# Optimization experiments

Measured on AMD Instinct MI355X. Metric: run time of the kernel, lower is better.

The kernel has to match this reference:

```python
import jax, jax.numpy as jnp
from jax import lax

D_MODEL = 1024
BATCH = 8
SEQ = 2048
DEPTH = 1
DEC_BATCH = 128
DEC_SEQ = 4

A_HEAD = 64
A_HEADS = 8
A_WIDTH = A_HEADS * A_HEAD
A_RANK_W = 64
A_RANK_A = 64
A_RANK_G = 128
A_PROJ = 3 * A_WIDTH + A_RANK_W + A_RANK_A + A_RANK_G
A_LNX_EPS = 64e-5
B_HEADS = 4
B_HEAD = 128
B_WIDTH = B_HEADS * B_HEAD
CONV_K = 4
CONV_CH = 3 * B_WIDTH
B_PROJ = CONV_CH + 2 * B_HEADS + B_WIDTH
DELTA_CHUNK = 64
GATE_COLS = 2 * D_MODEL
IN_COLS = A_PROJ + B_PROJ + GATE_COLS
D_FF = 2816
RMS_EPS = 1e-6


F32 = jnp.float32


def _rms(x, w):
    x32 = x.astype(F32)
    y = x32 * lax.rsqrt(jnp.mean(x32 * x32, axis=-1, keepdims=True) + RMS_EPS) * w.astype(F32)
    return y.astype(x.dtype)


def _swiglu(x, wg, wu, wd):
    return (jax.nn.silu(x @ wg) * (x @ wu)) @ wd


def _l2norm(t):
    return t * lax.rsqrt(jnp.sum(t * t, axis=-1, keepdims=True) + 1e-6)


def _rwkv7(pa, s_shift, s_state, mu, w0, w2, a0, a2, g2, k_k, k_a, r_k, lnx_w, lnx_b):
    Bn, T, _ = pa.shape
    pa32 = pa.astype(F32)
    prev = jnp.concatenate([s_shift.astype(F32)[:, None], pa32[:, :-1]], axis=1)
    pm = pa32 + (prev - pa32) * mu.astype(F32)
    splits = (A_WIDTH, A_WIDTH + A_RANK_W, 2 * A_WIDTH + A_RANK_W,
              3 * A_WIDTH + A_RANK_W, 3 * A_WIDTH + A_RANK_W + A_RANK_A)
    r, wd, k, v, ad, gd = jnp.split(pm, splits, axis=-1)
    w_log = -jax.nn.softplus(-(w0.astype(F32) + jnp.tanh(wd) @ w2.astype(F32))) - 0.5
    decay = jnp.exp(-jnp.exp(w_log))
    a = jax.nn.sigmoid(a0.astype(F32) + ad @ a2.astype(F32))
    g = jax.nn.sigmoid(gd) @ g2.astype(F32)
    hs = lambda t: t.reshape(Bn, T, A_HEADS, A_HEAD)
    kk = hs(k * k_k.astype(F32))
    kk = kk / jnp.maximum(jnp.sqrt(jnp.sum(kk * kk, axis=-1, keepdims=True)), 1e-12)
    k = k * (1.0 + (a - 1.0) * k_a.astype(F32))
    r_h, k_h, v_h, a_h, d_h = hs(r), hs(k), hs(v), hs(a), hs(decay)

    def step(S, inp):
        r_t, d_t, k_t, v_t, kk_t, a_t = inp
        sa = jnp.einsum('bhvk,bhk->bhv', S, -kk_t)
        S = (S * d_t[:, :, None, :] + sa[..., None] * (kk_t * a_t)[:, :, None, :]
             + v_t[..., None] * k_t[:, :, None, :])
        return S, jnp.einsum('bhvk,bhk->bhv', S, r_t)

    xs = tuple(jnp.moveaxis(t, 1, 0) for t in (r_h, d_h, k_h, v_h, kk, a_h))
    S_fin, o = lax.scan(step, s_state.astype(F32), xs)
    o = jnp.moveaxis(o, 0, 1)
    mean = jnp.mean(o, axis=-1, keepdims=True)
    var = jnp.mean(jnp.square(o - mean), axis=-1, keepdims=True)
    o = ((o - mean) * lax.rsqrt(var + A_LNX_EPS)).reshape(Bn, T, A_WIDTH) * lnx_w.astype(F32) + lnx_b.astype(F32)
    bonus = jnp.sum(r_h * k_h * r_k.astype(F32), axis=-1, keepdims=True) * v_h
    o = (o + bonus.reshape(Bn, T, A_WIDTH)) * g
    return o, S_fin, pa32[:, -1]


def _chunked_gated_delta(q, k, v, beta, g, S0):
    Bn, T, H, DK = q.shape
    DV = v.shape[-1]
    C = min(DELTA_CHUNK, T)
    n = -(-T // C)
    pad = n * C - T

    def blk(t):
        t = jnp.pad(t, [(0, 0), (0, pad)] + [(0, 0)] * (t.ndim - 2))
        t = t.reshape((Bn, n, C) + t.shape[2:])
        return jnp.moveaxis(t, 3, 1)

    q, k, v, beta, g = blk(q), blk(k), blk(v), blk(beta), blk(g)
    gc = jnp.cumsum(g, axis=-1)
    idx = jnp.arange(C)
    incl = idx[:, None] >= idx[None, :]
    strict = idx[:, None] > idx[None, :]
    diff = gc[..., :, None] - gc[..., None, :]
    decay_mat = jnp.where(incl, jnp.exp(jnp.where(incl, diff, 0.0)), 0.0)
    kb = k * beta[..., None]
    A = jnp.where(strict, jnp.einsum('bhnik,bhnjk->bhnij', kb, k) * decay_mat, 0.0)
    M = A + jnp.eye(C, dtype=A.dtype)
    rhs = jnp.concatenate([v * beta[..., None], kb * jnp.exp(gc)[..., None]], axis=-1)
    sol = lax.linalg.triangular_solve(M, rhs, left_side=True, lower=True, unit_diagonal=True)
    u_c, w_c = sol[..., :DV], sol[..., DV:]
    qk = jnp.einsum('bhnik,bhnjk->bhnij', q, k) * decay_mat
    q_dec = q * jnp.exp(gc)[..., None]
    k_dec = k * jnp.exp(gc[..., -1:] - gc)[..., None]
    g_last = jnp.exp(gc[..., -1])

    def step(S, inp):
        u_t, w_t, qk_t, qd_t, kd_t, gl_t = inp
        v_new = u_t - jnp.einsum('bhck,bhkv->bhcv', w_t, S)
        o = jnp.einsum('bhck,bhkv->bhcv', qd_t, S) + jnp.einsum('bhij,bhjv->bhiv', qk_t, v_new)
        S = S * gl_t[..., None, None] + jnp.einsum('bhck,bhcv->bhkv', kd_t, v_new)
        return S, o

    xs = tuple(jnp.moveaxis(t, 2, 0) for t in (u_c, w_c, qk, q_dec, k_dec, g_last))
    S_fin, o = lax.scan(step, S0, xs)
    o = jnp.transpose(o, (1, 0, 3, 2, 4)).reshape(Bn, n * C, H, DV)[:, :T]
    return o, S_fin


def _gated_delta_branch(pb, s_conv, s_state, conv_w, A_log, dt_bias, norm_w):
    Bn, T, _ = pb.shape
    pb = pb.astype(F32)
    qkv = pb[..., :CONV_CH]
    a_in = pb[..., CONV_CH:CONV_CH + B_HEADS]
    b_in = pb[..., CONV_CH + B_HEADS:CONV_CH + 2 * B_HEADS]
    z = pb[..., CONV_CH + 2 * B_HEADS:]
    xp = jnp.concatenate([s_conv.astype(F32), qkv], axis=1)
    cw = conv_w.astype(F32)
    conv = sum(xp[:, i:i + T] * cw[i] for i in range(CONV_K))
    conv = jax.nn.silu(conv)
    new_conv = xp[:, T:]
    q, k, v = jnp.split(conv, 3, axis=-1)
    hs = lambda t: t.reshape(Bn, T, B_HEADS, B_HEAD)
    q = _l2norm(hs(q)) * (B_HEAD ** -0.5)
    k = _l2norm(hs(k))
    v = hs(v)
    beta = jax.nn.sigmoid(b_in)
    g = -jnp.exp(A_log.astype(F32)) * jax.nn.softplus(a_in + dt_bias.astype(F32))
    o, S_fin = _chunked_gated_delta(q, k, v, beta, g, s_state.astype(F32))
    o = o * lax.rsqrt(jnp.mean(o * o, axis=-1, keepdims=True) + RMS_EPS) * norm_w.astype(F32)
    o = o * jax.nn.silu(hs(z))
    return o.reshape(Bn, T, B_WIDTH), S_fin, new_conv


def _layer(x, s_rwkv, s_shift, s_delta, s_conv,
           ffn1_norm, ffn1_w_gate, ffn1_w_up, ffn1_w_down, mix_norm, w_in,
           rwkv_mu, rwkv_w0, rwkv_w2, rwkv_a0, rwkv_a2, rwkv_g2, rwkv_k_k, rwkv_k_a, rwkv_r_k,
           rwkv_lnx_w, rwkv_lnx_b, gdn_conv_w, gdn_A_log, gdn_dt_bias, gdn_norm_w,
           proj_a, proj_b, w_out, ffn2_norm, ffn2_w_gate, ffn2_w_up, ffn2_w_down):
    dt = x.dtype
    h = x + 0.5 * _swiglu(_rms(x, ffn1_norm), ffn1_w_gate, ffn1_w_up, ffn1_w_down)
    u = _rms(h, mix_norm)
    P = u @ w_in
    pa = P[..., :A_PROJ]
    pb = P[..., A_PROJ:A_PROJ + B_PROJ]
    gate_a = P[..., A_PROJ + B_PROJ:A_PROJ + B_PROJ + D_MODEL]
    gate_b = P[..., A_PROJ + B_PROJ + D_MODEL:]
    oa, rwkv_new, shift_new = _rwkv7(pa, s_shift, s_rwkv, rwkv_mu, rwkv_w0, rwkv_w2, rwkv_a0, rwkv_a2,
                                     rwkv_g2, rwkv_k_k, rwkv_k_a, rwkv_r_k, rwkv_lnx_w, rwkv_lnx_b)
    ob, delta_new, conv_new = _gated_delta_branch(pb, s_conv, s_delta, gdn_conv_w, gdn_A_log,
                                                  gdn_dt_bias, gdn_norm_w)
    merged = (jax.nn.sigmoid(gate_a) * (oa.astype(dt) @ proj_a)
              + jax.nn.sigmoid(gate_b) * (ob.astype(dt) @ proj_b))
    h = h + merged @ w_out
    h = h + 0.5 * _swiglu(_rms(h, ffn2_norm), ffn2_w_gate, ffn2_w_up, ffn2_w_down)
    return h, rwkv_new, shift_new, delta_new, conv_new


def setup_inputs(seed: int = 0) -> dict:
    key = jax.random.key(seed)
    ks = iter(jax.random.split(key, 48))
    L, D = DEPTH, D_MODEL

    def nrm(shape, scale):
        return jax.random.normal(next(ks), shape, F32) * scale

    inp = {}
    inp['x_prompt'] = nrm((BATCH, SEQ, D), 1.0)
    inp['x_sample'] = nrm((DEC_BATCH, DEC_SEQ, D), 1.0)
    inp['state_rwkv'] = nrm((L, DEC_BATCH, A_HEADS, A_HEAD, A_HEAD), 0.5)
    inp['state_rwkv_shift'] = nrm((L, DEC_BATCH, A_PROJ), 1.0)
    inp['state_delta'] = nrm((L, DEC_BATCH, B_HEADS, B_HEAD, B_HEAD), 0.1)
    inp['state_conv'] = nrm((L, DEC_BATCH, CONV_K - 1, CONV_CH), 1.0)
    inp['ffn1_norm'] = 1.0 + nrm((L, D), 0.05)
    inp['ffn1_w_gate'] = nrm((L, D, D_FF), D ** -0.5)
    inp['ffn1_w_up'] = nrm((L, D, D_FF), D ** -0.5)
    inp['ffn1_w_down'] = nrm((L, D_FF, D), D_FF ** -0.5)
    inp['mix_norm'] = 1.0 + nrm((L, D), 0.05)
    inp['w_in'] = nrm((L, D, IN_COLS), D ** -0.5)
    inp['rwkv_mu'] = jax.random.uniform(next(ks), (L, A_PROJ), F32)
    inp['rwkv_w0'] = -0.5 + nrm((L, A_WIDTH), 0.5)
    inp['rwkv_w2'] = nrm((L, A_RANK_W, A_WIDTH), A_RANK_W ** -0.5)
    inp['rwkv_a0'] = nrm((L, A_WIDTH), 0.1)
    inp['rwkv_a2'] = nrm((L, A_RANK_A, A_WIDTH), A_RANK_A ** -0.5)
    inp['rwkv_g2'] = nrm((L, A_RANK_G, A_WIDTH), A_RANK_G ** -0.5)
    inp['rwkv_k_k'] = 0.85 + nrm((L, A_WIDTH), 0.05)
    inp['rwkv_k_a'] = 1.0 + nrm((L, A_WIDTH), 0.05)
    inp['rwkv_r_k'] = nrm((L, A_HEADS, A_HEAD), 0.1)
    inp['rwkv_lnx_w'] = 1.0 + nrm((L, A_WIDTH), 0.05)
    inp['rwkv_lnx_b'] = nrm((L, A_WIDTH), 0.01)
    inp['gdn_conv_w'] = nrm((L, CONV_K, CONV_CH), CONV_K ** -0.5)
    inp['gdn_A_log'] = jnp.log(jax.random.uniform(next(ks), (L, B_HEADS), F32, 1.0, 16.0))
    inp['gdn_dt_bias'] = nrm((L, B_HEADS), 0.1)
    inp['gdn_norm_w'] = 1.0 + nrm((L, B_HEAD), 0.05)
    inp['proj_a'] = nrm((L, A_WIDTH, D), A_WIDTH ** -0.5)
    inp['proj_b'] = nrm((L, B_WIDTH, D), B_WIDTH ** -0.5)
    inp['w_out'] = nrm((L, D, D), D ** -0.5)
    inp['ffn2_norm'] = 1.0 + nrm((L, D), 0.05)
    inp['ffn2_w_gate'] = nrm((L, D, D_FF), D ** -0.5)
    inp['ffn2_w_up'] = nrm((L, D, D_FF), D ** -0.5)
    inp['ffn2_w_down'] = nrm((L, D_FF, D), D_FF ** -0.5)
    inp['final_norm'] = 1.0 + nrm((D,), 0.05)
    return inp


def reference(x_prompt, x_sample, state_rwkv, state_rwkv_shift, state_delta, state_conv,
              ffn1_norm, ffn1_w_gate, ffn1_w_up, ffn1_w_down, mix_norm, w_in,
              rwkv_mu, rwkv_w0, rwkv_w2, rwkv_a0, rwkv_a2, rwkv_g2, rwkv_k_k, rwkv_k_a, rwkv_r_k,
              rwkv_lnx_w, rwkv_lnx_b, gdn_conv_w, gdn_A_log, gdn_dt_bias, gdn_norm_w,
              proj_a, proj_b, w_out, ffn2_norm, ffn2_w_gate, ffn2_w_up, ffn2_w_down, final_norm):
# ... rest of the reference not shown
```

## Files before the change

kernel.hip:

```cpp
#include <hip/hip_runtime.h>
#include <cstdio>
#include <cstdint>

#ifndef MK_N_LAUNCHES
#define MK_N_LAUNCHES 1
#endif

#ifndef PROBE_SCAN2
#define PROBE_SCAN2 0
#endif
#ifndef PROBE_MODE
#define PROBE_MODE 0
#endif
#ifndef PROBE_LREP
#define PROBE_LREP -1
#endif
#ifndef PROBE_NX
#define PROBE_NX 4
#endif
#ifndef PROBE_REP
#define PROBE_REP -1
#endif
#define LAS __attribute__((address_space(3)))
#define GAS __attribute__((address_space(1)))
// ... 27 lines not shown
constexpr size_t WS_WAB = WS_BON + (size_t)M * 128;
constexpr size_t WS_W2T = WS_WAB + 32768;
constexpr size_t WS_A2T = WS_W2T + 65536;
constexpr size_t WS_G2T = WS_A2T + 65536;
static_assert(WS_G2T + 131072 <= 8 * MiB, "small arrays");
constexpr size_t WS_A = 8 * MiB;
constexpr size_t WS_WPT = 41 * MiB, WS_WOUTT = 43 * MiB;
constexpr size_t WS_W2UP = 45 * MiB;
constexpr size_t WS_W2DN = 56 * MiB;
constexpr size_t WS_B = 62 * MiB;
constexpr size_t WS_HID = WS_B;
constexpr size_t WS_PAQ = WS_B;
constexpr size_t WS_Z = WS_PAQ + (size_t)M * PAQ_W * 2;
constexpr size_t WS_GT = WS_Z + (size_t)M * Z_W * 2;
constexpr size_t WS_MRG = WS_B;
constexpr size_t WS_END = WS_GT + (size_t)M * GT_P * 2;
static_assert(WS_END <= 256 * MiB, "workspace map");
static_assert(WS_A + (size_t)M * D * 2 <= WS_WPT, "region A");
constexpr size_t DO_W1UP = O_DELTA_S * 4;
constexpr size_t DO_W1DN = DO_W1UP + (size_t)5632 * 1024 * 2;
constexpr size_t DO_WIN = O_RWKV_S * 4;
static_assert(DO_W1DN + (size_t)1024 * 2816 * 2 <= O_CONV_S * 4 && DO_WIN + (size_t)NIN * 1024 * 2 <= O_SHIFT_S * 4, "d_out scratch");

constexpr int NWAVES = 8, NTHREADS = 512;
constexpr int RING_BYTES = 131072, LDSCTL_OFF = RING_BYTES, MISC_OFF = LDSCTL_OFF + 320, LDS_BYTES = 147456;

__device__ __forceinline__ unsigned pkh(float lo, float hi) { f16x2 v; v.x = (_Float16)lo; v.y = (_Float16)hi; return __builtin_bit_cast(unsigned, v); }
__device__ __forceinline__ f32x2 unpk(unsigned u) { f16x2 v = __builtin_bit_cast(f16x2, u); f32x2 r; r.x = (float)v.x; r.y = (float)v.y; return r; }
__device__ __forceinline__ f32x4 unpk4(u32x2 u) { f32x2 a = unpk(u.x), b = unpk(u.y); return (f32x4){a.x, a.y, b.x, b.y}; }
__device__ __forceinline__ float h2f(h16 v) { return (float)__builtin_bit_cast(_Float16, v); }
__device__ __forceinline__ h2 bc2(float x) { const _Float16 h = (_Float16)x; return (h2){h, h}; }
__device__ __forceinline__ h2 u2h(unsigned u) { return __builtin_bit_cast(h2, u); }
__device__ __forceinline__ float fexp(float x) { return __builtin_amdgcn_exp2f(x * 1.44269504089f); }
__device__ __forceinline__ float frcp(float x) { return __builtin_amdgcn_rcpf(x); }
__device__ __forceinline__ float fsigmoid(float x) { return frcp(1.0f + fexp(-x)); }
// ... 76 lines not shown
            for (int m = 0; m < 4; ++m) {
                const int row = row0 + ai * HALF + m * 16; const float s = rs(row);
#pragma unroll
                for (int bj = 0; bj < 2; ++bj) {
                    f32x4 a = acc[ai][bj][m][0] * s, b = acc[ai][bj][m][1] * s;
                    if (u.pn >= 15) {
#pragma unroll
                        for (int i = 0; i < 4; ++i) { a[i] = fmaxf(fsigmoid(a[i]), 1e-7f); b[i] = fmaxf(fsigmoid(b[i]), 1e-7f); }
                    }
                    u32x4 w; w.x = pkh(a.x, a.y); w.y = pkh(a.z, a.w); w.z = pkh(b.x, b.y); w.w = pkh(b.z, b.w);
                    *(u32x4*)(base + (size_t)row * ld + col0 + bj * HALF) = w;
                }
            }
    }
};
struct EpiResid {
    static constexpr bool PERM = false, MID = false;
    const float* base0; const float* base1; int split_row;
    float* out; h16* outh; float* ssq; float alpha;
    __device__ __forceinline__ void operator()(const f32x4 (&acc)[2][2][4][2], const Unit& u, int wr, int wc, int fr, int fq) const {
        const int row0 = u.pm * BM + wr * 64 + fr, col0 = u.pn * BM + wc * 32 + 4 * fq;
#pragma unroll
        for (int ai = 0; ai < 2; ++ai)
#pragma unroll
            for (int m = 0; m < 4; ++m) {
                const int row = row0 + ai * HALF + m * 16;
                const float* bp = (row < split_row) ? base0 + (size_t)row * D : base1 + (size_t)(row - split_row) * D;
                float s = 0.f;
#pragma unroll
                for (int bj = 0; bj < 2; ++bj)
#pragma unroll
                    for (int n = 0; n < 2; ++n) {
                        const int col = col0 + bj * HALF + n * 16;
                        const f32x4 bv = *(const f32x4*)(bp + col); const f32x4 o = bv + acc[ai][bj][m][n] * alpha;
                        *(f32x4*)(out + (size_t)row * D + col) = o;
                        if (outh) { u32x2 w; w.x = pkh(o.x, o.y); w.y = pkh(o.z, o.w); *(u32x2*)(outh + (size_t)row * D + col) = w; }
                        s += (o.x * o.x + o.y * o.y) + (o.z * o.z + o.w * o.w);
                    }
                s += __shfl_xor(s, 16); s += __shfl_xor(s, 32);
                if (fq == 0) ssq[(size_t)row * 16 + u.pn * 4 + wc] = s;
            }
    }
};
struct EpiMerge {
    static constexpr bool PERM = true, MID = true;
    const h16* gt; h16* O; int mid_t;
    __device__ __forceinline__ void mid(f32x4 (&acc)[2][2][4][2], const Unit& u, int wr, int wc, int fr, int fq) const {
        asm volatile("" : "+v"(fr), "+v"(fq));
        const int row0 = u.pm * BM + wr * 64 + fr, col0 = u.pn * BM + wc * 32 + 8 * fq;
#pragma unroll
        for (int ai = 0; ai < 2; ++ai)
// ... 119 lines not shown
#undef PG8_KBODY
#undef PG8_SA
#undef PG8_SB
#undef PG8_STAGE
#undef PG8_LDA
#undef PG8_LDB
#undef PG8_MMA
#undef PG8_WAIT_V
#undef PG8_WAIT_L
#undef PG8_BAR
#undef PG8_SCHED
}
}

struct SResid {
    const float* base; float* out; h16* outh; float* ssq; float alpha;
    __device__ __forceinline__ void operator()(f32x4 sa, f32x4 sb, int row, int col, int pc, int t) const {
        const f32x4 bv = *(const f32x4*)(base + (size_t)row * D + col); const f32x4 o = bv + (sa + sb) * alpha;
        *(f32x4*)(out + (size_t)row * D + col) = o;
        if (outh) { u32x2 w; w.x = pkh(o.x, o.y); w.y = pkh(o.z, o.w); *(u32x2*)(outh + (size_t)row * D + col) = w; }
        float s = (o.x * o.x + o.y * o.y) + (o.z * o.z + o.w * o.w);
        s = row_sum16(s);
        if ((t & 15) == 0) ssq[(size_t)row * 16 + pc] = s;
    }
};
struct SMerge {
    const h16* gt; h16* O;
    __device__ __forceinline__ void operator()(f32x4 sa, f32x4 sb, int row, int col, int pc, int t) const {
        const f32x4 ga = unpk4(*(const u32x2*)(gt + (size_t)row * GT_P + col)), gb = unpk4(*(const u32x2*)(gt + (size_t)row * GT_P + 1024 + col));
        const f32x4 o = ga * sa + gb * sb;
        u32x2 w; w.x = pkh(o.x, o.y); w.y = pkh(o.z, o.w); *(u32x2*)(O + (size_t)row * D + col) = w;
    }
};
template <class SE>
// ... 151 lines not shown
        f32x4 v[4][4];
#pragma unroll
        for (int r = 0; r < 4; ++r) { const int m = m0 + r * NGW; if (m < M) { const float* xrow = (m < MP) ? a->in[0] + (size_t)m * D : a->in[1] + (size_t)(m - MP) * D; const f32x4* xr = (const f32x4*)xrow + F.lane;
#pragma unroll
            for (int j = 0; j < 4; ++j) v[r][j] = xr[64 * j]; } }
#pragma unroll
        for (int r = 0; r < 4; ++r) { const int m = m0 + r * NGW; if (m < M) { u32x2* o8 = (u32x2*)(xh + (size_t)m * D) + F.lane; float s = 0.f;
#pragma unroll
            for (int j = 0; j < 4; ++j) { const f32x4 t = v[r][j]; s += (t.x * t.x + t.y * t.y) + (t.z * t.z + t.w * t.w); u32x2 w; w.x = pkh(t.x, t.y); w.y = pkh(t.z, t.w); o8[64 * j] = w; }
            s = wave_sum(s);
            if (F.lane == 0) ssq0[(size_t)m * 16] = s; } }
    }
}

__device__ __forceinline__ void ab_gemv(KArgs a, Frame& F) {
    const h16* hh = (const h16*)(a->ws + WS_A); const h16* wab = (const h16*)(a->ws + WS_WAB); float* ab = (float*)(a->ws + WS_AB);
    pg8::RowScale rs{(const float*)(a->ws + WS_SSQ1), 16};
    const int gw = F.bx * NWAVES + F.wave, NGW = F.G * NWAVES, n = F.lane & 15, q = F.lane >> 4;
    for (int tile = gw; tile < M / 16; tile += NGW) {
        const h16* ap = hh + (size_t)(tile * 16 + n) * D + 8 * q; const h16* bp = wab + (size_t)n * D + 8 * q;
        f32x4 acc0 = (f32x4){0.f, 0.f, 0.f, 0.f}, acc1 = acc0;
#pragma unroll 8
        for (int st = 0; st < 32; st += 2) {
            const f16x8 a0 = *(const f16x8*)(ap + 32 * st), b0 = *(const f16x8*)(bp + 32 * st), a1 = *(const f16x8*)(ap + 32 * st + 32), b1 = *(const f16x8*)(bp + 32 * st + 32);
            acc0 = __builtin_amdgcn_mfma_f32_16x16x32_f16(a0, b0, acc0, 0, 0, 0); acc1 = __builtin_amdgcn_mfma_f32_16x16x32_f16(a1, b1, acc1, 0, 0, 0);
        }
        if (n < 8) {
#pragma unroll
            for (int i = 0; i < 4; ++i) { const int row = tile * 16 + 4 * q + i; ab[(size_t)row * 8 + n] = (acc0[i] + acc1[i]) * rs(row); }
        }
    }
// ... 132 lines not shown
            const float bp_ = row_sum16(rv_ * kp_ * rkb); \
            if (do_write && half == 0 && kq == 0) bon[(size_t)(row0_ + s_) * 32 + h * 4 + rwA] = bp_; } } while (0)

    {
        constexpr int RAWR = 0, RAWW = 8192, RAWK = 16384, RAWA = 24576, RAWV = 32768, RAW_END = 36864;
        constexpr int TWP = 144, CP = 136;
        constexpr int AO0 = RAW_END, AO_TW = 0, AO_AD = 16 * TWP, AO_R = 32 * TWP, AO_KK = AO_R + 16 * CP, AO_KR = AO_KK + 16 * CP, AO_SLOT = ((AO_KR + 16 * CP + 63) / 64) * 64;
        constexpr int VR0 = AO0 + 2 * AO_SLOT;
        constexpr int TLP = 40;
        constexpr int TL0 = VR0 + 4096, T_AR = 0, T_RR = 64 * TLP, T_BR = 2 * 64 * TLP, T_KR = 3 * 64 * TLP, T_BH = 4 * 64 * TLP, T_KH = 5 * 64 * TLP, T_PM = 6 * 64 * TLP, T_PC = T_PM + 256, TL_SLOT = T_PC + 256;
        constexpr int TFP = 68;
        constexpr int GG0 = TL0 + 3 * TL_SLOT, GG_TF = 0, GG_NK = 16 * TFP, GG_MB = GG_NK + 512, GG_MK = GG_MB + 512, GG_SLOT = ((GG_MK + 512 + 63) / 64) * 64, AM0 = GG0 + 2 * GG_SLOT, RC_END = AM0 + 1024;
        static_assert(RC_END <= RING_BYTES, "rwkv chunk LDS");
        const int n = kq, q = tsl;
        const int wu = __builtin_amdgcn_readfirstlane(w);
        constexpr int NIT = NBLK_P + 3;
        if (wu < 4) {
            float tri[4], mid[4];
#pragma unroll
            for (int s_ = 0; s_ < 4; ++s_) { tri[s_] = (4 * q + s_ <= n) ? 1.0f : 0.0f; mid[s_] = (4 * q + s_ <= 7) ? 1.0f : 0.0f; }
            const int trp = (4 * q + (n >> 2)) * CP + (16 * wu + 4 * (n & 3)) * 2;
            WG_BAR();
            for (int it = 0; it < NIT; ++it) {
                if (it >= 1 && it - 1 < NBLK_P) {
                    const int jc = it - 1; const LAS unsigned char* AO = lds + AO0 + (jc & 1) * AO_SLOT; LAS unsigned char* P = lds + TL0 + (jc % 3) * TL_SLOT;
                    f32x4 wacc = (f32x4){0.f, 0.f, 0.f, 0.f}, aacc = wacc;
#pragma unroll
                    for (int st = 0; st < 2; ++st) {
                        const f16x8 ta = *(const LAS f16x8*)(AO + AO_TW + n * TWP + q * 16 + st * 64);
                        const f16x8 aa = *(const LAS f16x8*)(AO + AO_AD + n * TWP + q * 16 + st * 64);
                        wacc = __builtin_amdgcn_mfma_f32_16x16x32_f16(ta, w2f[st], wacc, 0, 0, 0);
                        aacc = __builtin_amdgcn_mfma_f32_16x16x32_f16(aa, a2f[st], aacc, 0, 0, 0);
                    }
                    const f32x4 rv = unpk4(__builtin_bit_cast(u32x2, __builtin_amdgcn_ds_read_tr16_b64_v4i16((LAS v4i16_t*)(AO + AO_R + trp))));
                    const f32x4 kkv = unpk4(__builtin_bit_cast(u32x2, __builtin_amdgcn_ds_read_tr16_b64_v4i16((LAS v4i16_t*)(AO + AO_KK + trp))));
                    const f32x4 krv = unpk4(__builtin_bit_cast(u32x2, __builtin_amdgcn_ds_read_tr16_b64_v4i16((LAS v4i16_t*)(AO + AO_KR + trp))));
// ... 9 lines not shown
                    }
                    const float lmid = Lm[0], PM = fexp(lmid), c15 = fexp(Lf[0] - lmid);
                    f32x4 E, Em1, Ei;
#pragma unroll
                    for (int e = 0; e < 4; ++e) { E[e] = fexp(L[e] - lmid); Em1[e] = fexp(L[e] - ld[e] - lmid); Ei[e] = frcp(E[e]); }
                    const f32x4 E15 = Ei * c15;
                    const f32x4 kpv = krv * (1.0f + (av - 1.0f) * kab), kav = kkv * av;
                    LAS unsigned char* tw = P + kb * TLP + q * 8;
                    *(LAS f16x4*)(tw + T_AR) = cvt4(-kkv * Em1); *(LAS f16x4*)(tw + T_RR) = cvt4(rv * E);
                    *(LAS f16x4*)(tw + T_BR) = cvt4(kav * Ei); *(LAS f16x4*)(tw + T_KR) = cvt4(kpv * Ei);
                    *(LAS f16x4*)(tw + T_BH) = cvt4(kav * E15); *(LAS f16x4*)(tw + T_KH) = cvt4(kpv * E15);
                    if (q == 0) { *(LAS float*)(P + T_PM + kb * 4) = PM; *(LAS float*)(P + T_PC + kb * 4) = PM * c15; }
                    const int row0 = b * SEQ + 16 * jc;
#pragma unroll
                    for (int e = 0; e < 4; ++e) { const float bp = row_sum16(rv[e] * kpv[e] * rkb);
                        if (do_write && half == 0 && n == 0) bon[(size_t)(row0 + 4 * q + e) * 32 + h * 4 + wu] = bp; }
                }
                WG_BAR();
            }
        } else if (wu < 6) {
            const int wa = wu - 4;
            const h16* gbase = PAQ + (size_t)(b * SEQ) * PAQ_W;
            const unsigned gt0 = (unsigned)(((lane >> 3) * PAQ_W + (wa == 0 ? C_R + h * 64 : C_K + h * 64) + 8 * (lane & 7)) * 2);
            const unsigned gt1 = (unsigned)(((lane >> 3) * PAQ_W + (wa == 0 ? C_WD : C_AD) + 8 * (lane & 7)) * 2);
            const unsigned gtv = (unsigned)(((lane >> 2) * PAQ_W + C_V + h * 64 + 32 * half + 8 * (lane & 3)) * 2);
            const int d0 = (wa == 0) ? RAWR : RAWK, d1 = (wa == 0) ? RAWW : RAWA;
#define RC_DMA(j) do { const unsigned char* gb_ = (const unsigned char*)(gbase + (size_t)(16 * (j)) * PAQ_W); const int ro_ = ((16 * (j)) & 63) * 128; \
                __builtin_amdgcn_global_load_lds((const unsigned*)(gb_ + gt0), (LAS unsigned*)(lds + d0 + ro_), 16, 0, 0); \
                __builtin_amdgcn_global_load_lds((const unsigned*)(gb_ + gt0 + 8 * PAQ_W * 2), (LAS unsigned*)(lds + d0 + ro_ + 1024), 16, 0, 0); \
                __builtin_amdgcn_global_load_lds((const unsigned*)(gb_ + gt1), (LAS unsigned*)(lds + d1 + ro_), 16, 0, 0); \
                __builtin_amdgcn_global_load_lds((const unsigned*)(gb_ + gt1 + 8 * PAQ_W * 2), (LAS unsigned*)(lds + d1 + ro_ + 1024), 16, 0, 0); \
                __builtin_amdgcn_global_load_lds((const unsigned*)(gb_ + gtv), (LAS unsigned*)(lds + RAWV + (ro_ >> 1)), 16, 0, 0); } while (0)
            RC_DMA(0); RC_DMA(1);
            asm volatile("s_waitcnt vmcnt(0)" ::: "memory");
            const float mu_v0 = mu[C_V + h * 64 + 32 * half + 2 * kq], mu_v1 = mu[C_V + h * 64 + 32 * half + 2 * kq + 1];
// ... 17 lines not shown
                        { u32x2 t_; t_.x = pkh(a_.x, a_.y); t_.y = pkh(a_.z, a_.w); *(LAS u32x2*)(AO + AO_AD + i * TWP + kq * 8) = t_; }
                        { u32x2 t_; t_.x = pkh(k_.x, k_.y); t_.y = pkh(k_.z, k_.w); *(LAS u32x2*)(AO + AO_KR + i * CP + kq * 8) = t_; }
                        const f32x4 kkr = k_ * kkw;
                        float ss = (kkr.x * kkr.x + kkr.y * kkr.y) + (kkr.z * kkr.z + kkr.w * kkr.w);
                        ss = row_sum16(ss);
                        const float inv = frcp(fmaxf(__builtin_amdgcn_sqrtf(ss), 1e-12f));
                        { const f32x4 kn = kkr * inv; u32x2 t_; t_.x = pkh(kn.x, kn.y); t_.y = pkh(kn.z, kn.w); *(LAS u32x2*)(AO + AO_KK + i * CP + kq * 8) = t_; }
                        { const h2 cv2 = u2h(cvu), pv2 = u2h(pvu); const float c0 = (float)cv2.x, c1 = (float)cv2.y;
                          *(LAS unsigned*)(lds + VR0 + (it & 3) * 1024 + i * 64 + kq * 4) = pkh(c0 + ((float)pv2.x - c0) * mu_v0, c1 + ((float)pv2.y - c1) * mu_v1); }
                    }
                }
                if (it + 2 < NBLK_P) asm volatile("s_waitcnt vmcnt(5)" ::: "memory"); else asm volatile("s_waitcnt vmcnt(0)" ::: "memory");
                WG_BAR();
            }
#undef RC_DMA
        } else if (wu == 6) {
            const int tra = (4 * q + (n >> 2)) * TLP + (n & 3) * 8;
            WG_BAR();
            for (int it = 0; it < NIT; ++it) {
                if (it >= 2 && it - 2 < NBLK_P) {
                    const int jc = it - 2; const LAS unsigned char* P = lds + TL0 + (jc % 3) * TL_SLOT; LAS unsigned char* Gs = lds + GG0 + (jc & 1) * GG_SLOT; LAS unsigned char* AM = lds + AM0;
                    f32x4 nb = (f32x4){0.f, 0.f, 0.f, 0.f}, nk = nb, mb = nb, mk = nb;
#pragma unroll
                    for (int s_ = 0; s_ < 4; ++s_) {
                        const f16x4 ar = __builtin_bit_cast(f16x4, __builtin_amdgcn_ds_read_tr16_b64_v4i16((LAS v4i16_t*)(P + T_AR + 16 * s_ * TLP + tra)));
                        const f16x4 rr = __builtin_bit_cast(f16x4, __builtin_amdgcn_ds_read_tr16_b64_v4i16((LAS v4i16_t*)(P + T_RR + 16 * s_ * TLP + tra)));
                        const f16x4 br = __builtin_bit_cast(f16x4, __builtin_amdgcn_ds_read_tr16_b64_v4i16((LAS v4i16_t*)(P + T_BR + 16 * s_ * TLP + tra)));
                        const f16x4 kr = __builtin_bit_cast(f16x4, __builtin_amdgcn_ds_read_tr16_b64_v4i16((LAS v4i16_t*)(P + T_KR + 16 * s_ * TLP + tra)));
                        nb = MFMA16(ar, br, nb); nk = MFMA16(ar, kr, nk); mb = MFMA16(rr, br, mb); mk = MFMA16(rr, kr, mk);
                    }
#pragma unroll
// ... 506 lines not shown
            r1.x *= fsilu(z1.x); r1.y *= fsilu(z1.y); r1.z *= fsilu(z1.z); r1.w *= fsilu(z1.w);
            u32x4 wv; wv.x = pkh(r0.x, r0.y); wv.y = pkh(r0.z, r0.w); wv.z = pkh(r1.x, r1.y); wv.w = pkh(r1.z, r1.w);
            *(u32x4*)(OB + (size_t)row * D + 512 + col) = wv;
        }
        __syncthreads();
    }
}

__device__ __forceinline__ void final_norm(KArgs a, Frame& F) {
    pg8::RowScale rs{(const float*)(a->ws + WS_SSQ3), 16};
    const int gw = F.bx * NWAVES + F.wave, NGW = F.G * NWAVES;
    const f32x4* fw = (const f32x4*)a->in[34] + F.lane; f32x4 wv[4];
#pragma unroll
    for (int j = 0; j < 4; ++j) wv[j] = fw[64 * j];
    for (int m = gw; m < M; m += NGW) {
        f32x4* xr = (f32x4*)(a->out + (size_t)m * D) + F.lane; const float s = rs(m);
#pragma unroll
        for (int j = 0; j < 4; ++j) { const f32x4 v = xr[64 * j]; xr[64 * j] = v * s * wv[j]; }
    }
}

__device__ __forceinline__ void late_convert(KArgs a, Frame& F, int part, int nparts) {
    unsigned char* ws = a->ws;
    LAS float* scr = (LAS float*)(F.lds + F.wave * 16384);
    const int gw = part * NWAVES + F.wave, NGW = nparts * NWAVES;
    constexpr int I_UP = 16 * 176, I_DN = 44 * 32, I_PJ = 8 * 32, I_WO = 16 * 32;
    constexpr int NITEMS = I_UP + I_DN + 2 * I_PJ + I_WO;
    for (int it = gw; it < NITEMS; it += NGW) {
        int r = it;
        if (r < I_UP) { tr_up_item(a->in[31], a->in[32], a->in[30], (h16*)(ws + WS_W2UP), r, scr, F.lane); continue; } r -= I_UP;
        if (r < I_DN) { const int kb = r / 32, nb = r % 32; tr_item(a->in[33], D, 64 * kb, 32 * nb, nullptr, (h16*)(ws + WS_W2DN), FF, 32 * nb, 64 * kb, scr, F.lane); continue; } r -= I_DN;
        if (r < I_PJ) { const int kb = r / 32, nb = r % 32; tr_item(a->in[27], D, 64 * kb, 32 * nb, nullptr, (h16*)(ws + WS_WPT), D, 32 * nb, 64 * kb, scr, F.lane); continue; } r -= I_PJ;
        if (r < I_PJ) { const int kb = r / 32, nb = r % 32; tr_item(a->in[28], D, 64 * kb, 32 * nb, nullptr, (h16*)(ws + WS_WPT), D, 32 * nb, 512 + 64 * kb, scr, F.lane); continue; } r -= I_PJ;
// ... 20 lines not shown
#define PH_MASK 0xfff
#endif
#define IN(k) (((PH_MASK >> (k)) & 1) && lo <= (k) && (k) < hi)
#define SEAM(k) do { if (IN(k) && IN((k) + 1)) xcd_barrier(bar); } while (0)
    const int c = F.bx;

#define NREP(k) ((PROBE_REP == (k)) ? 2 : 1)
    if (IN(0)) for (int rep_ = 0; rep_ < NREP(0); ++rep_) { KArgs args = ka0; asm volatile("" : "+s"(args)); unsigned char* ws = args->ws; unsigned char* dob = (unsigned char*)args->out; (void)ws; (void)dob; p0_prologue(args, F); } SEAM(0);
    if (IN(1)) for (int rep_ = 0; rep_ < NREP(1); ++rep_) { KArgs args = ka0; asm volatile("" : "+s"(args)); unsigned char* ws = args->ws; unsigned char* dob = (unsigned char*)args->out; (void)ws; (void)dob;
        pg8::Gemm g{(const h16*)(ws + WS_A), (const h16*)(dob + DO_W1UP), D, D}; pg8::StaticOrder S; S.init(M, 5632, F.G, c);
        pg8::EpiSwiglu E{(h16*)(ws + WS_HID), pg8::RowScale{(const float*)(ws + WS_SSQ0), 1}};
        pg8::gemm_phase(F.lds, g, S, E);
    } SEAM(1);
    if (IN(2)) for (int rep_ = 0; rep_ < NREP(2); ++rep_) { KArgs args = ka0; asm volatile("" : "+s"(args)); unsigned char* ws = args->ws; unsigned char* dob = (unsigned char*)args->out; (void)ws; (void)dob;
        pg8::Gemm g{(const h16*)(ws + WS_HID), (const h16*)(dob + DO_W1DN), FF, FF}; pg8::StaticOrder S; S.init(MP, D, F.G, c);
        pg8::EpiResid E{args->in[0], args->in[1], MP, args->out, (h16*)(ws + WS_A), (float*)(ws + WS_SSQ1), 0.5f};
        pg8::gemm_phase(F.lds, g, S, E);
        SResid SE{args->in[1] - (size_t)MP * D, args->out, (h16*)(ws + WS_A), (float*)(ws + WS_SSQ1), 0.5f};
        if (c < 256) sample_gemm(F.lds, g.A, FF, g.Bt, FF, SE, c, F.tid);
    } SEAM(2);
    if (IN(3)) for (int rep_ = 0; rep_ < NREP(3); ++rep_) { KArgs args = ka0; asm volatile("" : "+s"(args)); unsigned char* ws = args->ws; unsigned char* dob = (unsigned char*)args->out; (void)ws; (void)dob;
        pg8::Gemm g{(const h16*)(ws + WS_A), (const h16*)(dob + DO_WIN), D, D}; pg8::StaticOrder S; S.init(M, NIN, F.G, c);
        pg8::EpiP E{(h16*)(ws + WS_PAQ), (h16*)(ws + WS_Z), (h16*)(ws + WS_GT), pg8::RowScale{(const float*)(ws + WS_SSQ1), 16}};
        pg8::gemm_phase(F.lds, g, S, E);
        ab_gemv(args, F);
    } SEAM(3);
    if (IN(4)) for (int rep_ = 0; rep_ < NREP(4); ++rep_) { KArgs args = ka0; asm volatile("" : "+s"(args)); gdn_prep(args, F); } SEAM(4);
    if (IN(5)) for (int rep_ = 0; rep_ < NREP(5); ++rep_) { KArgs args = ka0; asm volatile("" : "+s"(args)); unsigned char* ws = args->ws; unsigned char* dob = (unsigned char*)args->out; (void)ws; (void)dob;
        const int mode = (MK_N_LAUNCHES == 1) ? 0 : args->pad;
        if (F.G == 256) { if (c < 128) { if (mode == 0 || mode == 1 || mode == 5 || mode == 6 || mode == 8 || mode == 9 || mode == 10) rwkv_role(args, F, c, mode); } else { if (mode == 0 || mode == 2 || mode == 3 || mode == 4 || mode >= 11) gdn_role(args, F, c - 128, mode); if (mode == 0) late_convert(args, F, c - 128, 128); } }
    } SEAM(5);
    if (IN(6)) for (int rep_ = 0; rep_ < NREP(6); ++rep_) { KArgs args = ka0; asm volatile("" : "+s"(args)); unsigned char* ws = args->ws; unsigned char* dob = (unsigned char*)args->out; (void)ws; (void)dob; post_phase(args, F); } SEAM(6);
    if (IN(7)) for (int rep_ = 0; rep_ < NREP(7); ++rep_) { KArgs args = ka0; asm volatile("" : "+s"(args)); unsigned char* ws = args->ws; unsigned char* dob = (unsigned char*)args->out; (void)ws; (void)dob;
        pg8::Gemm g{(const h16*)(ws + WS_A), (const h16*)(ws + WS_WPT), D, D}; pg8::StaticOrder S; S.init(MP, D, F.G, c);
        pg8::EpiMerge E{(const h16*)(ws + WS_GT), (h16*)(ws + WS_MRG), 8};
        pg8::gemm_phase(F.lds, g, S, E);
        SMerge SE{(const h16*)(ws + WS_GT), (h16*)(ws + WS_MRG)};
        if (c < 256) sample_gemm(F.lds, g.A, D, g.Bt, D, SE, c, F.tid);
    } SEAM(7);
    if (IN(8)) for (int rep_ = 0; rep_ < NREP(8); ++rep_) { KArgs args = ka0; asm volatile("" : "+s"(args)); unsigned char* ws = args->ws; unsigned char* dob = (unsigned char*)args->out; (void)ws; (void)dob;
        pg8::Gemm g{(const h16*)(ws + WS_MRG), (const h16*)(ws + WS_WOUTT), D, D}; pg8::StaticOrder S; S.init(MP, D, F.G, c);
        pg8::EpiResid E{args->out, args->out, M, args->out, (h16*)(ws + WS_A), (float*)(ws + WS_SSQ2), 1.0f};
        pg8::gemm_phase(F.lds, g, S, E);
        SResid SE{args->out, args->out, (h16*)(ws + WS_A), (float*)(ws + WS_SSQ2), 1.0f};
        if (c < 256) sample_gemm(F.lds, g.A, D, g.Bt, D, SE, c, F.tid);
    } SEAM(8);
    if (IN(9)) for (int rep_ = 0; rep_ < NREP(9); ++rep_) { KArgs args = ka0; asm volatile("" : "+s"(args)); unsigned char* ws = args->ws; unsigned char* dob = (unsigned char*)args->out; (void)ws; (void)dob;
        pg8::Gemm g{(const h16*)(ws + WS_A), (const h16*)(ws + WS_W2UP), D, D}; pg8::StaticOrder S; S.init(M, 5632, F.G, c);
        pg8::EpiSwiglu E{(h16*)(ws + WS_HID), pg8::RowScale{(const float*)(ws + WS_SSQ2), 16}};
        pg8::gemm_phase(F.lds, g, S, E);
    } SEAM(9);
    if (IN(10)) for (int rep_ = 0; rep_ < NREP(10); ++rep_) { KArgs args = ka0; asm volatile("" : "+s"(args)); unsigned char* ws = args->ws; unsigned char* dob = (unsigned char*)args->out; (void)ws; (void)dob;
        pg8::Gemm g{(const h16*)(ws + WS_HID), (const h16*)(ws + WS_W2DN), FF, FF}; pg8::StaticOrder S; S.init(MP, D, F.G, c);
        pg8::EpiResid E{args->out, args->out, M, args->out, nullptr, (float*)(ws + WS_SSQ3), 0.5f};
        pg8::gemm_phase(F.lds, g, S, E);
        SResid SE{args->out, args->out, nullptr, (float*)(ws + WS_SSQ3), 0.5f};
        if (c < 256) sample_gemm(F.lds, g.A, FF, g.Bt, FF, SE, c, F.tid);
    } SEAM(10);
    if (IN(11)) for (int rep_ = 0; rep_ < NREP(11); ++rep_) { KArgs args = ka0; asm volatile("" : "+s"(args)); unsigned char* ws = args->ws; unsigned char* dob = (unsigned char*)args->out; (void)ws; (void)dob; final_norm(args, F); }
#undef IN
#undef SEAM
}

extern "C" void kernel_launch(void* const* d_in, const int* in_sizes, int n_in, void* d_out, int out_size, void* d_ws, size_t ws_size, hipStream_t stream) {
    static int grid = 0;
    if (grid == 0) {
        if (n_in != 35 || in_sizes[0] != MP * D || in_sizes[1] != MS * D || (size_t)out_size != O_END || ws_size < WS_END) {
            fprintf(stderr, "kernel_launch: unexpected shapes: n_in %d in0 %d out %d ws %zu (need %zu)\n", n_in, n_in > 0 ? in_sizes[0] : -1, out_size, ws_size, (size_t)WS_END); grid = -1; return; }
        int dev = 0, cus = 0, per_cu = 0;
        if (hipGetDevice(&dev) != hipSuccess || hipDeviceGetAttribute(&cus, hipDeviceAttributeMultiprocessorCount, dev) != hipSuccess) { fprintf(stderr, "kernel_launch: device query failed\n"); grid = -1; return; }
        if (hipFuncSetAttribute((const void*)mk_fwd, hipFuncAttributeMaxDynamicSharedMemorySize, LDS_BYTES) != hipSuccess) { fprintf(stderr, "kernel_launch: hipFuncSetAttribute failed\n"); grid = -1; return; }
// ... 19 lines not shown
```

Baseline: 1.336 ms.

## Carry residual stream in fp16 between phases instead of fp32 round-trips

The residual epilogues of the FFN-down, out-projection and second FFN-down GEMMs now read the residual from an fp16 copy and write only an fp16 result, no longer an fp32 buffer. New fp16 hidden buffers are placed in output scratch and workspace, and the final norm reads the fp16 copy. This removes fp32 residual reads and writes across several phases, cutting memory traffic. It also remaps which wave handles which RWKV chunk subtask and hoists per-key weight loads. The cost is reduced residual precision, since every hidden state is rounded to fp16 between sublayers.

```diff
diff --git a/kernel.hip b/kernel.hip
--- a/kernel.hip
+++ b/kernel.hip
@@ -65,11 +65,13 @@
 constexpr size_t WS_Z = WS_PAQ + (size_t)M * PAQ_W * 2;
 constexpr size_t WS_GT = WS_Z + (size_t)M * Z_W * 2;
 constexpr size_t WS_MRG = WS_B;
+constexpr size_t WS_H3H = 160 * MiB;
 constexpr size_t WS_END = WS_GT + (size_t)M * GT_P * 2;
 static_assert(WS_END <= 256 * MiB, "workspace map");
 static_assert(WS_A + (size_t)M * D * 2 <= WS_WPT, "region A");
 constexpr size_t DO_W1UP = O_DELTA_S * 4;
 constexpr size_t DO_W1DN = DO_W1UP + (size_t)5632 * 1024 * 2;
+constexpr size_t DO_H1H = (size_t)MP * D * 2;
 constexpr size_t DO_WIN = O_RWKV_S * 4;
 static_assert(DO_W1DN + (size_t)1024 * 2816 * 2 <= O_CONV_S * 4 && DO_WIN + (size_t)NIN * 1024 * 2 <= O_SHIFT_S * 4, "d_out scratch");
 
@@ -176,10 +178,11 @@
             }
     }
 };
+template <bool RH, bool WF, bool WH>
 struct EpiResid {
     static constexpr bool PERM = false, MID = false;
     const float* base0; const float* base1; int split_row;
-    float* out; h16* outh; float* ssq; float alpha;
+    const h16* resh; float* out; h16* outh; float* ssq; float alpha;
     __device__ __forceinline__ void operator()(const f32x4 (&acc)[2][2][4][2], const Unit& u, int wr, int wc, int fr, int fq) const {
         const int row0 = u.pm * BM + wr * 64 + fr, col0 = u.pn * BM + wc * 32 + 4 * fq;
 #pragma unroll
@@ -194,9 +197,9 @@
 #pragma unroll
                     for (int n = 0; n < 2; ++n) {
                         const int col = col0 + bj * HALF + n * 16;
-                        const f32x4 bv = *(const f32x4*)(bp + col); const f32x4 o = bv + acc[ai][bj][m][n] * alpha;
-                        *(f32x4*)(out + (size_t)row * D + col) = o;
-                        if (outh) { u32x2 w; w.x = pkh(o.x, o.y); w.y = pkh(o.z, o.w); *(u32x2*)(outh + (size_t)row * D + col) = w; }
+                        const f32x4 bv = RH ? unpk4(*(const u32x2*)(resh + (size_t)row * D + col)) : *(const f32x4*)(bp + col); const f32x4 o = bv + acc[ai][bj][m][n] * alpha;
+                        if (WF) *(f32x4*)(out + (size_t)row * D + col) = o;
+                        if (WH) { u32x2 w; w.x = pkh(o.x, o.y); w.y = pkh(o.z, o.w); *(u32x2*)(outh + (size_t)row * D + col) = w; }
                         s += (o.x * o.x + o.y * o.y) + (o.z * o.z + o.w * o.w);
                     }
                 s += __shfl_xor(s, 16); s += __shfl_xor(s, 32);
@@ -346,10 +349,10 @@
 }
 
 struct SResid {
-    const float* base; float* out; h16* outh; float* ssq; float alpha;
+    const float* base; const h16* resh; float* out; h16* outh; float* ssq; float alpha;
     __device__ __forceinline__ void operator()(f32x4 sa, f32x4 sb, int row, int col, int pc, int t) const {
-        const f32x4 bv = *(const f32x4*)(base + (size_t)row * D + col); const f32x4 o = bv + (sa + sb) * alpha;
-        *(f32x4*)(out + (size_t)row * D + col) = o;
+        const f32x4 bv = resh ? unpk4(*(const u32x2*)(resh + (size_t)row * D + col)) : *(const f32x4*)(base + (size_t)row * D + col); const f32x4 o = bv + (sa + sb) * alpha;
+        if (out) *(f32x4*)(out + (size_t)row * D + col) = o;
         if (outh) { u32x2 w; w.x = pkh(o.x, o.y); w.y = pkh(o.z, o.w); *(u32x2*)(outh + (size_t)row * D + col) = w; }
         float s = (o.x * o.x + o.y * o.y) + (o.z * o.z + o.w * o.w);
         s = row_sum16(s);
@@ -531,7 +534,7 @@
 }
 
 __device__ __forceinline__ void ab_gemv(KArgs a, Frame& F) {
-    const h16* hh = (const h16*)(a->ws + WS_A); const h16* wab = (const h16*)(a->ws + WS_WAB); float* ab = (float*)(a->ws + WS_AB);
+    const h16* hh = (const h16*)((const unsigned char*)a->out + DO_H1H); const h16* wab = (const h16*)(a->ws + WS_WAB); float* ab = (float*)(a->ws + WS_AB);
     pg8::RowScale rs{(const float*)(a->ws + WS_SSQ1), 16};
     const int gw = F.bx * NWAVES + F.wave, NGW = F.G * NWAVES, n = F.lane & 15, q = F.lane >> 4;
     for (int tile = gw; tile < M / 16; tile += NGW) {
@@ -694,12 +697,18 @@
         static_assert(RC_END <= RING_BYTES, "rwkv chunk LDS");
         const int n = kq, q = tsl;
         const int wu = __builtin_amdgcn_readfirstlane(w);
+        const int bcg = (wu == 6) ? 3 : wu;
         constexpr int NIT = NBLK_P + 3;
-        if (wu < 4) {
+        if (wu < 3 || wu == 6) {
             float tri[4], mid[4];
 #pragma unroll
             for (int s_ = 0; s_ < 4; ++s_) { tri[s_] = (4 * q + s_ <= n) ? 1.0f : 0.0f; mid[s_] = (4 * q + s_ <= 7) ? 1.0f : 0.0f; }
-            const int trp = (4 * q + (n >> 2)) * CP + (16 * wu + 4 * (n & 3)) * 2;
+            const int trp = (4 * q + (n >> 2)) * CP + (16 * bcg + 4 * (n & 3)) * 2;
+            const int kb = 16 * bcg + n;
+            const float w0b = a->in[13][h * 64 + kb], a0b = a->in[15][h * 64 + kb], kab = a->in[19][h * 64 + kb], rkb = a->in[20][h * 64 + kb];
+            f16x8 w2f[2], a2f[2];
+            { const h16* w2t = (const h16*)(a->ws + WS_W2T) + (size_t)(h * 64 + kb) * 64 + 8 * q; const h16* a2t = (const h16*)(a->ws + WS_A2T) + (size_t)(h * 64 + kb) * 64 + 8 * q;
+              w2f[0] = *(const f16x8*)w2t; w2f[1] = *(const f16x8*)(w2t + 32); a2f[0] = *(const f16x8*)a2t; a2f[1] = *(const f16x8*)(a2t + 32); }
             WG_BAR();
             for (int it = 0; it < NIT; ++it) {
                 if (it >= 1 && it - 1 < NBLK_P) {
@@ -739,11 +748,11 @@
                     const int row0 = b * SEQ + 16 * jc;
 #pragma unroll
                     for (int e = 0; e < 4; ++e) { const float bp = row_sum16(rv[e] * kpv[e] * rkb);
-                        if (do_write && half == 0 && n == 0) bon[(size_t)(row0 + 4 * q + e) * 32 + h * 4 + wu] = bp; }
+                        if (do_write && half == 0 && n == 0) bon[(size_t)(row0 + 4 * q + e) * 32 + h * 4 + bcg] = bp; }
                 }
                 WG_BAR();
             }
-        } else if (wu < 6) {
+        } else if (wu == 4 || wu == 5) {
             const int wa = wu - 4;
             const h16* gbase = PAQ + (size_t)(b * SEQ) * PAQ_W;
             const unsigned gt0 = (unsigned)(((lane >> 3) * PAQ_W + (wa == 0 ? C_R + h * 64 : C_K + h * 64) + 8 * (lane & 7)) * 2);
@@ -791,7 +800,7 @@
                 WG_BAR();
             }
 #undef RC_DMA
-        } else if (wu == 6) {
+        } else if (wu == 3) {
             const int tra = (4 * q + (n >> 2)) * TLP + (n & 3) * 8;
             WG_BAR();
             for (int it = 0; it < NIT; ++it) {
@@ -1328,9 +1337,9 @@
 #pragma unroll
     for (int j = 0; j < 4; ++j) wv[j] = fw[64 * j];
     for (int m = gw; m < M; m += NGW) {
-        f32x4* xr = (f32x4*)(a->out + (size_t)m * D) + F.lane; const float s = rs(m);
-#pragma unroll
-        for (int j = 0; j < 4; ++j) { const f32x4 v = xr[64 * j]; xr[64 * j] = v * s * wv[j]; }
+        f32x4* xr = (f32x4*)(a->out + (size_t)m * D) + F.lane; const u32x2* hr = (const u32x2*)((const h16*)(a->ws + WS_H3H) + (size_t)m * D) + F.lane; const float s = rs(m);
+#pragma unroll
+        for (int j = 0; j < 4; ++j) { const f32x4 v = unpk4(hr[64 * j]); xr[64 * j] = v * s * wv[j]; }
     }
 }
 
@@ -1381,13 +1390,13 @@
     } SEAM(1);
     if (IN(2)) for (int rep_ = 0; rep_ < NREP(2); ++rep_) { KArgs args = ka0; asm volatile("" : "+s"(args)); unsigned char* ws = args->ws; unsigned char* dob = (unsigned char*)args->out; (void)ws; (void)dob;
         pg8::Gemm g{(const h16*)(ws + WS_HID), (const h16*)(dob + DO_W1DN), FF, FF}; pg8::StaticOrder S; S.init(MP, D, F.G, c);
-        pg8::EpiResid E{args->in[0], args->in[1], MP, args->out, (h16*)(ws + WS_A), (float*)(ws + WS_SSQ1), 0.5f};
+        pg8::EpiResid<true, false, true> E{nullptr, nullptr, MP, (const h16*)(ws + WS_A), nullptr, (h16*)(dob + DO_H1H), (float*)(ws + WS_SSQ1), 0.5f};
         pg8::gemm_phase(F.lds, g, S, E);
-        SResid SE{args->in[1] - (size_t)MP * D, args->out, (h16*)(ws + WS_A), (float*)(ws + WS_SSQ1), 0.5f};
+        SResid SE{nullptr, (const h16*)(ws + WS_A), nullptr, (h16*)(dob + DO_H1H), (float*)(ws + WS_SSQ1), 0.5f};
         if (c < 256) sample_gemm(F.lds, g.A, FF, g.Bt, FF, SE, c, F.tid);
     } SEAM(2);
     if (IN(3)) for (int rep_ = 0; rep_ < NREP(3); ++rep_) { KArgs args = ka0; asm volatile("" : "+s"(args)); unsigned char* ws = args->ws; unsigned char* dob = (unsigned char*)args->out; (void)ws; (void)dob;
-        pg8::Gemm g{(const h16*)(ws + WS_A), (const h16*)(dob + DO_WIN), D, D}; pg8::StaticOrder S; S.init(M, NIN, F.G, c);
+        pg8::Gemm g{(const h16*)(dob + DO_H1H), (const h16*)(dob + DO_WIN), D, D}; pg8::StaticOrder S; S.init(M, NIN, F.G, c);
         pg8::EpiP E{(h16*)(ws + WS_PAQ), (h16*)(ws + WS_Z), (h16*)(ws + WS_GT), pg8::RowScale{(const float*)(ws + WS_SSQ1), 16}};
         pg8::gemm_phase(F.lds, g, S, E);
         ab_gemv(args, F);
@@ -1407,9 +1416,9 @@
     } SEAM(7);
     if (IN(8)) for (int rep_ = 0; rep_ < NREP(8); ++rep_) { KArgs args = ka0; asm volatile("" : "+s"(args)); unsigned char* ws = args->ws; unsigned char* dob = (unsigned char*)args->out; (void)ws; (void)dob;
         pg8::Gemm g{(const h16*)(ws + WS_MRG), (const h16*)(ws + WS_WOUTT), D, D}; pg8::StaticOrder S; S.init(MP, D, F.G, c);
-        pg8::EpiResid E{args->out, args->out, M, args->out, (h16*)(ws + WS_A), (float*)(ws + WS_SSQ2), 1.0f};
+        pg8::EpiResid<true, false, true> E{nullptr, nullptr, M, (const h16*)(dob + DO_H1H), nullptr, (h16*)(ws + WS_A), (float*)(ws + WS_SSQ2), 1.0f};
         pg8::gemm_phase(F.lds, g, S, E);
-        SResid SE{args->out, args->out, (h16*)(ws + WS_A), (float*)(ws + WS_SSQ2), 1.0f};
+        SResid SE{nullptr, (const h16*)(dob + DO_H1H), nullptr, (h16*)(ws + WS_A), (float*)(ws + WS_SSQ2), 1.0f};
         if (c < 256) sample_gemm(F.lds, g.A, D, g.Bt, D, SE, c, F.tid);
     } SEAM(8);
     if (IN(9)) for (int rep_ = 0; rep_ < NREP(9); ++rep_) { KArgs args = ka0; asm volatile("" : "+s"(args)); unsigned char* ws = args->ws; unsigned char* dob = (unsigned char*)args->out; (void)ws; (void)dob;
@@ -1419,9 +1428,9 @@
     } SEAM(9);
     if (IN(10)) for (int rep_ = 0; rep_ < NREP(10); ++rep_) { KArgs args = ka0; asm volatile("" : "+s"(args)); unsigned char* ws = args->ws; unsigned char* dob = (unsigned char*)args->out; (void)ws; (void)dob;
         pg8::Gemm g{(const h16*)(ws + WS_HID), (const h16*)(ws + WS_W2DN), FF, FF}; pg8::StaticOrder S; S.init(MP, D, F.G, c);
-        pg8::EpiResid E{args->out, args->out, M, args->out, nullptr, (float*)(ws + WS_SSQ3), 0.5f};
+        pg8::EpiResid<true, false, true> E{nullptr, nullptr, M, (const h16*)(ws + WS_A), nullptr, (h16*)(ws + WS_H3H), (float*)(ws + WS_SSQ3), 0.5f};
         pg8::gemm_phase(F.lds, g, S, E);
-        SResid SE{args->out, args->out, nullptr, (float*)(ws + WS_SSQ3), 0.5f};
+        SResid SE{nullptr, (const h16*)(ws + WS_A), nullptr, (h16*)(ws + WS_H3H), (float*)(ws + WS_SSQ3), 0.5f};
         if (c < 256) sample_gemm(F.lds, g.A, FF, g.Bt, FF, SE, c, F.tid);
     } SEAM(10);
     if (IN(11)) for (int rep_ = 0; rep_ < NREP(11); ++rep_) { KArgs args = ka0; asm volatile("" : "+s"(args)); unsigned char* ws = args->ws; unsigned char* dob = (unsigned char*)args->out; (void)ws; (void)dob; final_norm(args, F); }
```

After: 1.252 ms. -6.3%, faster.
